# Optimization experiments

Measured on AMD Instinct MI355X. Metric: run time of the kernel, lower is better.

## Reference

```python
import jax, jax.numpy as jnp
from jax import lax
import numpy as np

D_MODEL = 1024
BATCH = 4
SEQ = 4096
DEPTH = 1
DEC_BATCH = 32
DEC_SEQ = 8
PAST_LEN = 8192
PAGE_SIZE = 128

SB_HEADS = 8
SB_HEAD_DIM = 64
SB_WIDTH = SB_HEADS * SB_HEAD_DIM
Q_BLOCK = 128
SB_BIAS_HI = -6.0
SB_BIAS_LO = -11.0
RET_HEADS = 4
RET_QK_DIM = 128
RET_V_DIM = 256
RET_QK_WIDTH = RET_HEADS * RET_QK_DIM
RET_V_WIDTH = RET_HEADS * RET_V_DIM
RET_CHUNK = 128
ROPE_BASE = 10000.0
D_FF = 2816
NORM_EPS = 1e-6
POOL_NUM = 5
POOL_DEN = 4
IN_WIDTH = 3 * SB_WIDTH + 2 * RET_QK_WIDTH + 2 * RET_V_WIDTH + 2 * D_MODEL


F32 = jnp.float32


def rms_norm(x, g):
    xf = x.astype(F32)
    y = xf * lax.rsqrt(jnp.mean(xf * xf, axis=-1, keepdims=True) + NORM_EPS)
    return (y * g.astype(F32)).astype(x.dtype)


def swiglu(x, w_gu, w_down):
    g, u = jnp.split(x @ w_gu, 2, axis=-1)
    return (jax.nn.silu(g) * u) @ w_down


def rope(x, pos):
    half = x.shape[-1] // 2
    freq = ROPE_BASE ** (-jnp.arange(half, dtype=F32) / half)
    ang = pos.astype(F32)[:, None] * freq[None, :]
    cos = jnp.cos(ang)[None, :, None, :]
    sin = jnp.sin(ang)[None, :, None, :]
    xf = x.astype(F32)
    x1, x2 = xf[..., :half], xf[..., half:]
    return jnp.concatenate([x1 * cos - x2 * sin, x2 * cos + x1 * sin], axis=-1).astype(x.dtype)


def sb_block(q, k, v, q_pos, bias):
    z = jnp.einsum('bqhd,bkhd->bhqk', q.astype(F32), k.astype(F32)) * (SB_HEAD_DIM ** -0.5)
    z = z + bias.astype(F32)[None, :, None, None]
    k_pos = jnp.arange(k.shape[1])
    mask = k_pos[None, :] < q_pos[:, None]
    log_stay = jnp.where(mask, jax.nn.log_sigmoid(-z), 0.0)
    tail = lax.cumsum(log_stay, axis=3, reverse=True) - log_stay
    a = jnp.where(mask, jnp.exp(jax.nn.log_sigmoid(z) + tail), 0.0)
    return jnp.einsum('bhqk,bkhd->bqhd', a, v.astype(F32)).astype(q.dtype)


def stick_breaking(q, k, v, q_start, bias):
    B, Tq, H, D = q.shape
    qb = Q_BLOCK if Tq % Q_BLOCK == 0 else Tq
    nb = Tq // qb
    q_blocks = q.reshape(B, nb, qb, H, D).transpose(1, 0, 2, 3, 4)
    pos = (q_start + jnp.arange(Tq)).reshape(nb, qb)
    out = lax.map(lambda a: sb_block(a[0], k, v, a[1], bias), (q_blocks, pos))
    return out.transpose(1, 0, 2, 3, 4).reshape(B, Tq, H, D)


def retention(q, k, v, state):
    B, T, H, DK = q.shape
    DV = v.shape[-1]
    C = RET_CHUNK if T % RET_CHUNK == 0 else T
    n = T // C
    log_gamma = jnp.log1p(-jnp.exp2(-5.0 - jnp.arange(H, dtype=F32)))
    idx = jnp.arange(C, dtype=F32)
    diff = idx[:, None] - idx[None, :]
    decay_in = jnp.where(diff >= 0, jnp.exp(log_gamma[:, None, None] * jnp.maximum(diff, 0.0)), 0.0)
    decay_q = jnp.exp(log_gamma[:, None] * (idx + 1.0))[None, :, :, None]
    decay_k = jnp.exp(log_gamma[:, None] * (C - 1.0 - idx))[None, :, :, None]
    decay_c = jnp.exp(log_gamma * C)[None, :, None, None]

    def chunks(a):
        return a.astype(F32).reshape(B, n, C, H, a.shape[-1]).transpose(1, 0, 3, 2, 4)

    qc, kc, vc = chunks(q), chunks(k * (DK ** -0.5)), chunks(v)

    def step(S, inp):
        qi, ki, vi = inp
        inner = jnp.einsum('bhcd,bhsd->bhcs', qi, ki) * decay_in[None]
        o = jnp.einsum('bhcs,bhsv->bhcv', inner, vi) + jnp.einsum('bhcd,bhdv->bhcv', qi, S) * decay_q
        S = S * decay_c + jnp.einsum('bhsd,bhsv->bhdv', ki * decay_k, vi)
        return S, o

    S, o = lax.scan(step, state.astype(F32), (qc, kc, vc))
    o = o.transpose(1, 0, 3, 2, 4).reshape(B, T, H, DV)
    return o.astype(v.dtype), S.astype(state.dtype)


def mixer(u, k_past, v_past, ret_state, q_start, w_in, sb_bias, ret_gn_g, w_sb_out, w_ret_out, w_o):
    B, T, _ = u.shape
    sizes = [SB_WIDTH] * 3 + [RET_QK_WIDTH] * 2 + [RET_V_WIDTH] * 2 + [D_MODEL] * 2
    cuts = [int(c) for c in np.cumsum(sizes)[:-1]]
    q_sb, k_sb, v_sb, q_r, k_r, v_r, g_r, a_sb, a_r = jnp.split(u @ w_in, cuts, axis=-1)
    pos = q_start + jnp.arange(T)
    q_sb = q_sb.reshape(B, T, SB_HEADS, SB_HEAD_DIM)
    k_sb = k_sb.reshape(B, T, SB_HEADS, SB_HEAD_DIM)
    v_sb = v_sb.reshape(B, T, SB_HEADS, SB_HEAD_DIM)
    if k_past is None:
        keys, vals = k_sb, v_sb
    else:
        keys = jnp.concatenate([k_past.astype(k_sb.dtype), k_sb], axis=1)
        vals = jnp.concatenate([v_past.astype(v_sb.dtype), v_sb], axis=1)
    o_sb = stick_breaking(q_sb, keys, vals, q_start, sb_bias).reshape(B, T, SB_WIDTH)
    q_r = rope(q_r.reshape(B, T, RET_HEADS, RET_QK_DIM), pos)
    k_r = rope(k_r.reshape(B, T, RET_HEADS, RET_QK_DIM), pos)
    v_r = v_r.reshape(B, T, RET_HEADS, RET_V_DIM)
    o_r, new_state = retention(q_r, k_r, v_r, ret_state)
    o_rf = o_r.astype(F32)
    o_rf = o_rf * lax.rsqrt(jnp.mean(o_rf * o_rf, axis=-1, keepdims=True) + NORM_EPS)
    o_r = (o_rf.reshape(B, T, RET_V_WIDTH) * ret_gn_g.astype(F32)).astype(u.dtype)
    o_r = jax.nn.silu(g_r) * o_r
    m = jax.nn.sigmoid(a_sb) * (o_sb @ w_sb_out) + jax.nn.sigmoid(a_r) * (o_r @ w_ret_out)
    return m @ w_o, k_sb, v_sb, new_state


def layer(x, k_past, v_past, ret_state, q_start, p):
    (g_f1_pre, w_f1_gu, w_f1_down, g_f1_post, g_m_pre, w_in, sb_bias, ret_gn_g, w_sb_out, w_ret_out, w_o,
     g_m_post, g_f2_pre, w_f2_gu, w_f2_down, g_f2_post) = p
    h = x + 0.5 * rms_norm(swiglu(rms_norm(x, g_f1_pre), w_f1_gu, w_f1_down), g_f1_post)
    mix, k_new, v_new, s_new = mixer(rms_norm(h, g_m_pre), k_past, v_past, ret_state, q_start,
                                     w_in, sb_bias, ret_gn_g, w_sb_out, w_ret_out, w_o)
    h = h + rms_norm(mix, g_m_post)
    h = h + 0.5 * rms_norm(swiglu(rms_norm(h, g_f2_pre), w_f2_gu, w_f2_down), g_f2_post)
    return h, k_new, v_new, s_new


def setup_inputs(seed: int = 0) -> dict:
    key = jax.random.key(seed)
    ks = jax.random.split(key, 32)
    n_pages = PAST_LEN // PAGE_SIZE
    n_used = DEC_BATCH * n_pages
    n_pool = (n_used * POOL_NUM) // POOL_DEN

    def w(k, shape, fan_in):
        return jax.random.normal(k, shape, F32) * (fan_in ** -0.5)

    def gain(k, dim):
        return 1.0 + 0.02 * jax.random.normal(k, (DEPTH, dim), F32)

    page_table = jax.random.permutation(ks[5], n_pool)[:n_used].reshape(DEC_BATCH, n_pages).astype(jnp.int32)
    sb_bias = (jnp.linspace(SB_BIAS_HI, SB_BIAS_LO, SB_HEADS, dtype=F32)[None, :]
               + 0.1 * jax.random.normal(ks[21], (DEPTH, SB_HEADS), F32))
    return {
        'x_prompt': jax.random.normal(ks[0], (BATCH, SEQ, D_MODEL), F32),
        'x_sample': jax.random.normal(ks[1], (DEC_BATCH, DEC_SEQ, D_MODEL), F32),
        'cache_k': jax.random.normal(ks[2], (DEPTH, n_pool, PAGE_SIZE, SB_HEADS, SB_HEAD_DIM), F32),
        'cache_v': jax.random.normal(ks[3], (DEPTH, n_pool, PAGE_SIZE, SB_HEADS, SB_HEAD_DIM), F32),
        'state_ret': jax.random.normal(ks[4], (DEPTH, DEC_BATCH, RET_HEADS, RET_QK_DIM, RET_V_DIM), F32),
        'page_table': page_table,
        'g_ffn1_pre': gain(ks[6], D_MODEL),
        'w_ffn1_gu': w(ks[7], (DEPTH, D_MODEL, 2 * D_FF), D_MODEL),
        'w_ffn1_down': w(ks[8], (DEPTH, D_FF, D_MODEL), D_FF),
        'g_ffn1_post': gain(ks[9], D_MODEL),
        'g_mix_pre': gain(ks[10], D_MODEL),
        'w_in': w(ks[11], (DEPTH, D_MODEL, IN_WIDTH), D_MODEL),
        'sb_bias': sb_bias,
        'ret_gn_g': gain(ks[12], RET_V_WIDTH),
        'w_sb_out': w(ks[13], (DEPTH, SB_WIDTH, D_MODEL), SB_WIDTH),
        'w_ret_out': w(ks[14], (DEPTH, RET_V_WIDTH, D_MODEL), RET_V_WIDTH),
        'w_o': w(ks[15], (DEPTH, D_MODEL, D_MODEL), D_MODEL),
        'g_mix_post': gain(ks[16], D_MODEL),
        'g_ffn2_pre': gain(ks[17], D_MODEL),
        'w_ffn2_gu': w(ks[18], (DEPTH, D_MODEL, 2 * D_FF), D_MODEL),
        'w_ffn2_down': w(ks[19], (DEPTH, D_FF, D_MODEL), D_FF),
        'g_ffn2_post': gain(ks[20], D_MODEL),
    }


def reference(x_prompt, x_sample, cache_k, cache_v, state_ret, page_table,
              g_ffn1_pre, w_ffn1_gu, w_ffn1_down, g_ffn1_post, g_mix_pre, w_in, sb_bias, ret_gn_g,
              w_sb_out, w_ret_out, w_o, g_mix_post, g_ffn2_pre, w_ffn2_gu, w_ffn2_down, g_ffn2_post):
    n_seq, n_pages = page_table.shape
    past_len = n_pages * PAGE_SIZE
    hp, hs = x_prompt, x_sample
    kp_l, vp_l, sp_l, ks_l, vs_l, ss_l = [], [], [], [], [], []
    for l in range(DEPTH):
        p = (g_ffn1_pre[l], w_ffn1_gu[l], w_ffn1_down[l], g_ffn1_post[l], g_mix_pre[l], w_in[l],
             sb_bias[l], ret_gn_g[l], w_sb_out[l], w_ret_out[l], w_o[l], g_mix_post[l], g_ffn2_pre[l],
             w_ffn2_gu[l], w_ffn2_down[l], g_ffn2_post[l])
        s0 = jnp.zeros((hp.shape[0], RET_HEADS, RET_QK_DIM, RET_V_DIM), state_ret.dtype)
        hp, kp, vp, sp = layer(hp, None, None, s0, 0, p)
        k_past = cache_k[l][page_table].reshape(n_seq, past_len, SB_HEADS, SB_HEAD_DIM)
        v_past = cache_v[l][page_table].reshape(n_seq, past_len, SB_HEADS, SB_HEAD_DIM)
        hs, kn, vn, sn = layer(hs, k_past, v_past, state_ret[l], past_len, p)
        kp_l.append(kp); vp_l.append(vp); sp_l.append(sp)
        ks_l.append(kn); vs_l.append(vn); ss_l.append(sn)
    return (hp, hs, jnp.stack(kp_l), jnp.stack(vp_l), jnp.stack(sp_l),
            jnp.stack(ks_l), jnp.stack(vs_l), jnp.stack(ss_l))
```

## Files before the change

kernel.hip:

```cpp
#include <hip/hip_runtime.h>
#include <cstdio>
#include <cstdint>
#ifndef PROBE_REP
#define PROBE_REP -1
#endif

constexpr int DM = 1024, NBATCH = 4, SEQ = 4096, MP = NBATCH * SEQ, DECB = 32, DECS = 8, MS = DECB * DECS, MT = MP + MS;
constexpr int PAST = 8192, PAGE = 128, NPAGES = PAST / PAGE, NPOOL = 2560;
constexpr int SBH = 8, SBD = 64, SBW = 512, RH = 4, RDK = 128, RDV = 256, RQW = 512, RVW = 1024, DFF = 2816, INW = 6656;
constexpr float NORM_EPS = 1e-6f;
constexpr float LOG2E = 1.4426950408889634f;
constexpr size_t OUT_YP = 0, OUT_YS = OUT_YP + (size_t)MP * DM, OUT_KP = OUT_YS + (size_t)MS * DM, OUT_VP = OUT_KP + (size_t)MP * SBW, OUT_SP = OUT_VP + (size_t)MP * SBW,
                 OUT_KS = OUT_SP + (size_t)NBATCH * RH * RDK * RDV, OUT_VS = OUT_KS + (size_t)MS * SBW, OUT_SS = OUT_VS + (size_t)MS * SBW, OUT_END = OUT_SS + (size_t)DECB * RH * RDK * RDV;

#define GAS __attribute__((address_space(1)))
#define LAS __attribute__((address_space(3)))
typedef unsigned short bf16_t;
typedef short bf16x8 __attribute__((ext_vector_type(8)));
typedef short s16x4 __attribute__((ext_vector_type(4)));
typedef float f32x4 __attribute__((ext_vector_type(4)));
typedef float f32x2 __attribute__((ext_vector_type(2)));
typedef float f32x16 __attribute__((ext_vector_type(16)));
typedef unsigned u32x4 __attribute__((ext_vector_type(4)));
typedef unsigned u32x2 __attribute__((ext_vector_type(2)));
// ... 235 lines not shown
        if (nloc == 0u) { xcd_barrier_complete(bar, b.x, nloc, nx); b.st[0] = nloc; b.st[1] = nx; }
        const unsigned old = xb_add(&bar[XB_XSUB(b.x)], 1u);
        const unsigned gen = old / nloc;
        if (old + 1u == (gen + 1u) * nloc) {
            __builtin_amdgcn_fence(__ATOMIC_RELEASE, "agent");
            asm volatile("s_waitcnt vmcnt(0)" ::: "memory");
            const unsigned og = xb_add(&bar[XB_TOP], 1u);
            const unsigned tg = og / nx;
            if (og + 1u == (tg + 1u) * nx) xb_add(&bar[XB_TOPGEN], 1u);
            else XB_SPIN(xb_ld(&bar[XB_TOPGEN]) == tg, bar);
            __builtin_amdgcn_fence(__ATOMIC_ACQUIRE, "agent");
            xb_add(&bar[XB_XGEN(b.x)], 1u);
            asm volatile("s_waitcnt vmcnt(0)" ::: "memory");
        } else {
            XB_SPIN(xb_ld(&bar[XB_XGEN(b.x)]) == gen, bar);
            __builtin_amdgcn_fence(__ATOMIC_ACQUIRE, "agent");
            asm volatile("s_waitcnt vmcnt(0)" ::: "memory");
        }
    }
    __syncthreads();
}

struct Args { const float* in[22]; float* out; unsigned char* ws; int ph_lo, ph_hi, p5mask, pad; };
struct Frame {
    LAS unsigned char* lds;
    int tid, lane, wave, vcu, G;
};

__device__ __forceinline__ float wave_sum(float v) {
#pragma unroll
    for (int o = 1; o < 64; o <<= 1) v += __shfl_xor(v, o);
    return v;
}
__device__ __forceinline__ unsigned f2bf(float f) { unsigned u = __builtin_bit_cast(unsigned, f); return (u + 0x7fffu + ((u >> 16) & 1u)) >> 16; }
__device__ __forceinline__ unsigned pk2(float lo, float hi) { return f2bf(lo) | (f2bf(hi) << 16); }

__device__ __forceinline__ void p0_transpose_item(const float* W, int K, int N, bf16_t* WT, int drow0, int scol0, int k0, LAS float* scr, int lane) {
#pragma unroll 8
    for (int i = 0; i < 32; ++i) { const int kk = 2 * i + (lane >> 5); scr[kk * 33 + (lane & 31)] = W[(size_t)(k0 + kk) * N + scol0 + (lane & 31)]; }
    LDS_WAIT(); asm volatile("" ::: "memory");
    const int c = lane & 7;
#pragma unroll
    for (int j = 0; j < 4; ++j) { const int n = (lane >> 3) + 8 * j; const LAS float* s = scr + (8 * c) * 33 + n;
        u32x4 o; o.x = pk2(s[0 * 33], s[1 * 33]); o.y = pk2(s[2 * 33], s[3 * 33]); o.z = pk2(s[4 * 33], s[5 * 33]); o.w = pk2(s[6 * 33], s[7 * 33]);
        *(GAS u32x4*)(WT + (size_t)(drow0 + n) * K + k0 + 8 * c) = o; }
    LDS_WAIT(); asm volatile("" ::: "memory");
}
__device__ __forceinline__ int gu_src(int n) { const int p = n >> 8, j = n & 255; return (j < 128) ? 128 * p + j : DFF + 128 * p + (j - 128); }
__device__ __forceinline__ int in_src(int n) {
    if (n < 1536 || n >= 2560) return n;
    const int base = (n < 2048) ? 1536 : 2048, r = n - base, p = r >> 8, j = r & 255, head = 2 * p + ((j >> 6) & 1), half = j >> 7, i = j & 63;
    return base + head * 128 + half * 64 + i;
}
__device__ __forceinline__ const float* xrow_ptr(const Args& a, int m) { return (m < MP) ? a.in[0] + (size_t)m * DM : a.in[1] + (size_t)(m - MP) * DM; }

template <bool HAS_F, bool WRITE_XN>
__device__ __forceinline__ void row_update(const float* base, const bf16_t* f, float coef, const float* gpost, float* out, const float* gpre, bf16_t* xn, int lane, const float* slabrow = nullptr, int nsl = 0) {
    f32x4 v[4];
#pragma unroll
    for (int j = 0; j < 4; ++j) v[j] = ((const GAS f32x4*)base)[lane + 64 * j];
    if constexpr (HAS_F) {
        f32x4 fv[4]; float s = 0.f;
#pragma unroll
        for (int j = 0; j < 4; ++j) {
            if (slabrow != nullptr) { f32x4 a = {0.f, 0.f, 0.f, 0.f}; for (int k = 0; k < nsl; ++k) a += ((const GAS f32x4*)(slabrow + (size_t)k * 256 * 1024))[lane + 64 * j]; fv[j] = a; }
            else { const u32x2 w = ((const GAS u32x2*)f)[lane + 64 * j]; fv[j] = (f32x4){bf_lo(w.x), bf_hi(w.x), bf_lo(w.y), bf_hi(w.y)}; }
            s += (fv[j].x * fv[j].x + fv[j].y * fv[j].y) + (fv[j].z * fv[j].z + fv[j].w * fv[j].w); }
        const float rstd = coef * (1.0f / sqrtf(wave_sum(s) * (1.f / DM) + NORM_EPS));
#pragma unroll
        for (int j = 0; j < 4; ++j) { const f32x4 gp = ((const GAS f32x4*)gpost)[lane + 64 * j]; v[j] = v[j] + fv[j] * rstd * gp; }
#pragma unroll
        for (int j = 0; j < 4; ++j) ((GAS f32x4*)out)[lane + 64 * j] = v[j];
    }
    if constexpr (WRITE_XN) {
        float s2 = 0.f;
#pragma unroll
        for (int j = 0; j < 4; ++j) s2 += (v[j].x * v[j].x + v[j].y * v[j].y) + (v[j].z * v[j].z + v[j].w * v[j].w);
        const float r2 = 1.0f / sqrtf(wave_sum(s2) * (1.f / DM) + NORM_EPS);
#pragma unroll
        for (int j = 0; j < 4; ++j) { const f32x4 gp = ((const GAS f32x4*)gpre)[lane + 64 * j]; const f32x4 o = v[j] * r2 * gp;
            u32x2 w; w.x = cvt_pk_bf16(o.x, o.y); w.y = cvt_pk_bf16(o.z, o.w); ((GAS u32x2*)xn)[lane + 64 * j] = w; }
    }
}

struct EpiGU {
    bf16_t* O;
    __device__ __forceinline__ void operator()(const f32x4 (&acc)[2][2][4][2], const pg8::Unit& u, int wr, int wc, int fr, int fq) const {
        const int row0 = u.pm * 256 + wr * 64 + fr, col0 = u.pn * 128 + wc * 32 + 8 * fq;
#pragma unroll
        for (int ai = 0; ai < 2; ++ai)
#pragma unroll
            for (int m = 0; m < 4; ++m) {
                const f32x4 g0 = acc[ai][0][m][0], g1 = acc[ai][0][m][1], u0 = acc[ai][1][m][0], u1 = acc[ai][1][m][1];
                u32x4 w; w.x = cvt_pk_bf16(siluf_(g0[0]) * u0[0], siluf_(g0[1]) * u0[1]); w.y = cvt_pk_bf16(siluf_(g0[2]) * u0[2], siluf_(g0[3]) * u0[3]);
                w.z = cvt_pk_bf16(siluf_(g1[0]) * u1[0], siluf_(g1[1]) * u1[1]); w.w = cvt_pk_bf16(siluf_(g1[2]) * u1[2], siluf_(g1[3]) * u1[3]);
                *(u32x4*)(O + (size_t)(row0 + ai * 128 + m * 16) * DFF + col0) = w; }
    }
};
struct EpiBf16 {
    bf16_t* O; int ldc; float* slab; int sl;
    __device__ __forceinline__ void operator()(const f32x4 (&acc)[2][2][4][2], const pg8::Unit& u, int wr, int wc, int fr, int fq) const {
        const int row0 = u.pm * 256 + wr * 64 + fr, col0 = u.pn * 256 + wc * 32 + 8 * fq;
        if (slab != nullptr && u.pm == 64) {
            float* sb = slab + (size_t)(u.kt0 / sl) * 256 * 1024 + (size_t)(wr * 64 + fr) * 1024 + col0;
#pragma unroll
            for (int ai = 0; ai < 2; ++ai)
#pragma unroll
                for (int m = 0; m < 4; ++m)
#pragma unroll
                    for (int bj = 0; bj < 2; ++bj) { float* p = sb + (size_t)(ai * 128 + m * 16) * 1024 + bj * 128; *(f32x4*)p = acc[ai][bj][m][0]; *(f32x4*)(p + 4) = acc[ai][bj][m][1]; }
            return; }
#pragma unroll
        for (int ai = 0; ai < 2; ++ai)
#pragma unroll
            for (int m = 0; m < 4; ++m) { bf16_t* rowp = O + (size_t)(row0 + ai * 128 + m * 16) * ldc + col0;
#pragma unroll
                for (int bj = 0; bj < 2; ++bj) { const f32x4 v0 = acc[ai][bj][m][0], v1 = acc[ai][bj][m][1];
                    u32x4 w; w.x = cvt_pk_bf16(v0[0], v0[1]); w.y = cvt_pk_bf16(v0[2], v0[3]); w.z = cvt_pk_bf16(v1[0], v1[1]); w.w = cvt_pk_bf16(v1[2], v1[3]);
                    *(u32x4*)(rowp + bj * 128) = w; } }
    }
};
template <bool ADD> struct EpiGate {
    bf16_t* O; const bf16_t* gate; const bf16_t* T;
    __device__ __forceinline__ void operator()(const f32x4 (&acc)[2][2][4][2], const pg8::Unit& u, int wr, int wc, int fr, int fq) const {
        const int row0 = u.pm * 256 + wr * 64 + fr, col0 = u.pn * 256 + wc * 32 + 8 * fq;
#pragma unroll
        for (int ai = 0; ai < 2; ++ai)
#pragma unroll
            for (int m = 0; m < 4; ++m) { const size_t off = (size_t)(row0 + ai * 128 + m * 16) * DM + col0;
#pragma unroll
                for (int bj = 0; bj < 2; ++bj) { const f32x4 v0 = acc[ai][bj][m][0], v1 = acc[ai][bj][m][1];
                    const u32x4 gw = *(const u32x4*)(gate + off + bj * 128);
                    float o[8] = {v0[0] * bf_lo(gw.x), v0[1] * bf_hi(gw.x), v0[2] * bf_lo(gw.y), v0[3] * bf_hi(gw.y), v1[0] * bf_lo(gw.z), v1[1] * bf_hi(gw.z), v1[2] * bf_lo(gw.w), v1[3] * bf_hi(gw.w)};
                    if constexpr (ADD) { const u32x4 tw = *(const u32x4*)(T + off + bj * 128);
                        o[0] += bf_lo(tw.x); o[1] += bf_hi(tw.x); o[2] += bf_lo(tw.y); o[3] += bf_hi(tw.y); o[4] += bf_lo(tw.z); o[5] += bf_hi(tw.z); o[6] += bf_lo(tw.w); o[7] += bf_hi(tw.w); }
                    u32x4 w; w.x = cvt_pk_bf16(o[0], o[1]); w.y = cvt_pk_bf16(o[2], o[3]); w.z = cvt_pk_bf16(o[4], o[5]); w.w = cvt_pk_bf16(o[6], o[7]);
                    *(u32x4*)(O + off + bj * 128) = w; } }
    }
};
struct EpiIn {
    unsigned char* ws; float* out; const f32x2* tab;
    __device__ __forceinline__ void store8(bf16_t* p, const f32x4& v0, const f32x4& v1, float sc) const {
        u32x4 w; w.x = cvt_pk_bf16(v0[0] * sc, v0[1] * sc); w.y = cvt_pk_bf16(v0[2] * sc, v0[3] * sc); w.z = cvt_pk_bf16(v1[0] * sc, v1[1] * sc); w.w = cvt_pk_bf16(v1[2] * sc, v1[3] * sc);
        *(u32x4*)p = w; }
    __device__ __forceinline__ void operator()(const f32x4 (&acc)[2][2][4][2], const pg8::Unit& u, int wr, int wc, int fr, int fq) const {
        const int row0 = u.pm * 256 + wr * 64 + fr, pn = u.pn, cw = wc * 32 + 8 * fq;
        if (pn < 6) {
            const int which = pn >> 1, colt = (pn & 1) * 256 + cw;
            bf16_t* O = (bf16_t*)(ws + (which == 0 ? WS_QSB : which == 1 ? WS_KSB : WS_VSB));
            const float sc = (which == 0) ? 0.125f * LOG2E : 1.0f;
#pragma unroll
            for (int ai = 0; ai < 2; ++ai)
#pragma unroll
                for (int m = 0; m < 4; ++m) { const int row = row0 + ai * 128 + m * 16;
#pragma unroll
                    for (int bj = 0; bj < 2; ++bj) { store8(O + (size_t)row * SBW + colt + bj * 128, acc[ai][bj][m][0], acc[ai][bj][m][1], sc);
                        if (which != 0) { float* fo = (row < MP) ? out + (which == 1 ? OUT_KP : OUT_VP) + (size_t)row * SBW : out + (which == 1 ? OUT_KS : OUT_VS) + (size_t)(row - MP) * SBW;
                            *(f32x4*)(fo + colt + bj * 128) = acc[ai][bj][m][0]; *(f32x4*)(fo + colt + bj * 128 + 4) = acc[ai][bj][m][1]; } } }
        } else if (pn < 10) {
            const bool isq = pn < 8; const int p = (pn - 6) & 1, head = 2 * p + (wc >> 1), i0 = 32 * (wc & 1) + 8 * fq;
            bf16_t* O = (bf16_t*)(ws + (isq ? WS_QD : WS_KI));
            const float lg = (head == 0) ? -0.04580368961312479f : (head == 1) ? -0.02272007650008353f : (head == 2) ? -0.011315313227834146f : -0.005646563141142063f;
#pragma unroll
            for (int ai = 0; ai < 2; ++ai)
#pragma unroll
                for (int m = 0; m < 4; ++m) { const int row = row0 + ai * 128 + m * 16; const int tpos = (row < MP) ? (row & (SEQ - 1)) : SEQ + ((row - MP) & 7); const int c = tpos & 127;
                    const float sc = isq ? fast_exp2((float)(c + 1) * lg) : 0.08838834764831845f * fast_exp2(-(float)(c + 1) * lg);
                    const f32x4* tp = (const f32x4*)(tab + (size_t)tpos * 64 + i0);
                    const f32x4 t0 = tp[0], t1 = tp[1], t2 = tp[2], t3 = tp[3];
                    const f32x4 a0 = acc[ai][0][m][0], a1 = acc[ai][0][m][1], b0 = acc[ai][1][m][0], b1 = acc[ai][1][m][1];
                    const f32x4 r1a = {a0[0] * t0[0] - b0[0] * t0[1], a0[1] * t0[2] - b0[1] * t0[3], a0[2] * t1[0] - b0[2] * t1[1], a0[3] * t1[2] - b0[3] * t1[3]};
                    const f32x4 r1b = {a1[0] * t2[0] - b1[0] * t2[1], a1[1] * t2[2] - b1[1] * t2[3], a1[2] * t3[0] - b1[2] * t3[1], a1[3] * t3[2] - b1[3] * t3[3]};
                    const f32x4 r2a = {b0[0] * t0[0] + a0[0] * t0[1], b0[1] * t0[2] + a0[1] * t0[3], b0[2] * t1[0] + a0[2] * t1[1], b0[3] * t1[2] + a0[3] * t1[3]};
                    const f32x4 r2b = {b1[0] * t2[0] + a1[0] * t2[1], b1[1] * t2[2] + a1[1] * t2[3], b1[2] * t3[0] + a1[2] * t3[1], b1[3] * t3[2] + a1[3] * t3[3]};
                    bf16_t* rp = O + (size_t)row * RQW + head * 128 + i0;
                    store8(rp, r1a, r1b, sc); store8(rp + 64, r2a, r2b, sc); }
        } else {
            const int which = (pn - 10) >> 2, colt = ((pn - 10) & 3) * 256 + cw;
            bf16_t* O = (bf16_t*)(ws + (which == 0 ? WS_VR : which == 1 ? WS_GR : which == 2 ? WS_GA : WS_GB));
#pragma unroll
            for (int ai = 0; ai < 2; ++ai)
#pragma unroll
                for (int m = 0; m < 4; ++m) { const int row = row0 + ai * 128 + m * 16;
#pragma unroll
                    for (int bj = 0; bj < 2; ++bj) { f32x4 v0 = acc[ai][bj][m][0], v1 = acc[ai][bj][m][1];
                        if (which == 1) { v0 = (f32x4){siluf_(v0[0]), siluf_(v0[1]), siluf_(v0[2]), siluf_(v0[3])}; v1 = (f32x4){siluf_(v1[0]), siluf_(v1[1]), siluf_(v1[2]), siluf_(v1[3])}; }
                        else if (which >= 2) { v0 = (f32x4){sigmoidf_(v0[0]), sigmoidf_(v0[1]), sigmoidf_(v0[2]), sigmoidf_(v0[3])}; v1 = (f32x4){sigmoidf_(v1[0]), sigmoidf_(v1[1]), sigmoidf_(v1[2]), sigmoidf_(v1[3])}; }
                        store8(O + (size_t)row * RVW + colt + bj * 128, v0, v1, 1.0f); } }
        }
    }
};

typedef short v4i16_t __attribute__((ext_vector_type(4)));
#define MFMA32(a, b, c) __builtin_amdgcn_mfma_f32_32x32x16_bf16((a), (b), (c), 0, 0, 0)
__device__ __forceinline__ unsigned imgx(unsigned row) { return ((row & 3u) << 2) | ((row >> 2) & 3u); }
__device__ __forceinline__ unsigned off_b(unsigned row, unsigned ch) { return 256u * row + 16u * (ch ^ imgx(row)); }
__device__ __forceinline__ unsigned row_read_addr(unsigned lane, unsigned row0, unsigned s) { return off_b(row0 + (lane & 31u), 2u * s + (lane >> 5)); }
__device__ __forceinline__ unsigned tr_addr_nat(unsigned lane, unsigned c, unsigned ks, unsigned t) {
    const unsigned h = lane >> 5, blk = (lane >> 4) & 1u, q = (lane & 15u) >> 2, p = lane & 3u;
    return off_b(16u * ks + 8u * h + 4u * t + q, 4u * c + 2u * blk + (p >> 1)) + 8u * (p & 1u); }
__device__ __forceinline__ unsigned tr_addr_acc(unsigned lane, unsigned c, unsigned ks, unsigned t) {
    const unsigned h = lane >> 5, blk = (lane >> 4) & 1u, q = (lane & 15u) >> 2, p = lane & 3u;
    return off_b(16u * ks + 8u * t + 4u * h + q, 4u * c + 2u * blk + (p >> 1)) + 8u * (p & 1u); }
__device__ __forceinline__ s16x4 vtr(const LAS unsigned char* p) { return __builtin_bit_cast(s16x4, __builtin_amdgcn_ds_read_tr16_b64_v4i16((LAS v4i16_t*)p)); }
__device__ __forceinline__ bf16x8 cat8(s16x4 lo, s16x4 hi) { return (bf16x8){lo[0], lo[1], lo[2], lo[3], hi[0], hi[1], hi[2], hi[3]}; }
__device__ __forceinline__ int crow(int r, int hi) { return (r & 3) + 8 * (r >> 2) + 4 * hi; }
__device__ __forceinline__ bf16x8 pack8(const f32x16& x, int s) {
    u32x4 p; p.x = cvt_pk_bf16(x[8 * s], x[8 * s + 1]); p.y = cvt_pk_bf16(x[8 * s + 2], x[8 * s + 3]); p.z = cvt_pk_bf16(x[8 * s + 4], x[8 * s + 5]); p.w = cvt_pk_bf16(x[8 * s + 6], x[8 * s + 7]);
    return __builtin_bit_cast(bf16x8, p); }
__device__ __forceinline__ float ret_lg(int h) { return (h == 0) ? -0.04580368961312479f : (h == 1) ? -0.02272007650008353f : (h == 2) ? -0.011315313227834146f : -0.005646563141142063f; }

// ... 328 lines not shown
#pragma unroll
        for (int i = 0; i < 8; ++i) { const int row = 4 * i + lrow; u32x2 w; w.x = cvt_pk_bf16(vr[i][0], vr[i][1]); w.y = cvt_pk_bf16(vr[i][2], vr[i][3]);
            *(LAS u32x2*)(vslot + (lc >> 3) * 4096 + row * 64 + (lc & 7) * 8) = w; }
        if (tt > 0) DEC_LOAD(vr, a.in[3], tt - 1);
        asm volatile("s_waitcnt lgkmcnt(0)" ::: "memory");
        sbdec_pv(vslot, pa, o, lane);
        asm volatile("s_waitcnt lgkmcnt(0)" ::: "memory");
    }
#undef DEC_LOAD
    float* part = (float*)(ws + WS_DPART) + ((size_t)((sq * 16 + c) * 8 + h) * 8) * 64;
#pragma unroll
    for (int r = 0; r < 4; ++r)
#pragma unroll
        for (int d0 = 0; d0 < 2; ++d0) part[(size_t)(r + 4 * hi) * 64 + 32 * d0 + r32] = o[d0][r];
    float* pr = (float*)(ws + WS_DPART + 16 * MiB) + (size_t)((sq * 16 + c) * 8 + h) * 8;
    if (lane < 8) pr[lane] = R;
    __syncthreads();
}
__device__ __forceinline__ void sbdec_combine(unsigned char* ws, size_t e) {
    const int d = (int)(e & 63), q = (int)((e >> 6) & 7), h = (int)((e >> 9) & 7), sq = (int)(e >> 12);
    const float* part = (const float*)(ws + WS_DPART); const float* pr = (const float*)(ws + WS_DPART + 16 * MiB);
    float acc = 0.f, f = 1.0f;
#pragma unroll
    for (int c = 15; c >= 0; --c) { const size_t u = (size_t)((sq * 16 + c) * 8 + h) * 8 + q; acc += f * part[u * 64 + d]; f *= pr[u]; }
    ((bf16_t*)(ws + WS_OSB))[((size_t)MP + sq * 8 + q) * SBW + h * 64 + d] = (bf16_t)f2bf(acc);
}

__device__ __forceinline__ void p0_prologue(const Frame& F, const Args& a) {
    LAS float* scr = (LAS float*)(F.lds + RING_OFF + F.wave * 16384);
    const int gw = F.vcu * NWAVES + F.wave, NGW = F.G * NWAVES;
    unsigned char* ws = a.ws;
    constexpr int I_GU = (DM / 64) * (2 * DFF / 32), I_DN = (DFF / 64) * (DM / 32), I_IN = (DM / 64) * (INW / 32), I_SBO = (SBW / 64) * (DM / 32), I_RO = (RVW / 64) * (DM / 32), I_O = (DM / 64) * (DM / 32);
    constexpr int NITEMS = 2 * I_GU + 2 * I_DN + I_IN + I_SBO + I_RO + I_O;
    for (int it = gw; it < NITEMS; it += NGW) {
        int r = it;
        if (r < 2 * I_GU) { const int l = r / I_GU; r -= l * I_GU; const int nb = r % (2 * DFF / 32), kb = r / (2 * DFF / 32);
            p0_transpose_item(a.in[l ? 19 : 7], DM, 2 * DFF, (bf16_t*)(ws + (l ? WS_WGU2 : WS_WGU1)), 32 * nb, gu_src(32 * nb), 64 * kb, scr, F.lane); continue; } r -= 2 * I_GU;
        if (r < 2 * I_DN) { const int l = r / I_DN; r -= l * I_DN; const int nb = r % (DM / 32), kb = r / (DM / 32);
            p0_transpose_item(a.in[l ? 20 : 8], DFF, DM, (bf16_t*)(ws + (l ? WS_WDN2 : WS_WDN1)), 32 * nb, 32 * nb, 64 * kb, scr, F.lane); continue; } r -= 2 * I_DN;
        if (r < I_IN) { const int nb = r % (INW / 32), kb = r / (INW / 32);
            p0_transpose_item(a.in[11], DM, INW, (bf16_t*)(ws + WS_WIN), 32 * nb, in_src(32 * nb), 64 * kb, scr, F.lane); continue; } r -= I_IN;
        if (r < I_SBO) { const int nb = r % (DM / 32), kb = r / (DM / 32);
            p0_transpose_item(a.in[14], SBW, DM, (bf16_t*)(ws + WS_WSBO), 32 * nb, 32 * nb, 64 * kb, scr, F.lane); continue; } r -= I_SBO;
        if (r < I_RO) { const int nb = r % (DM / 32), kb = r / (DM / 32);
            p0_transpose_item(a.in[15], RVW, DM, (bf16_t*)(ws + WS_WRO), 32 * nb, 32 * nb, 64 * kb, scr, F.lane); continue; } r -= I_RO;
        { const int nb = r % (DM / 32), kb = r / (DM / 32);
            p0_transpose_item(a.in[16], DM, DM, (bf16_t*)(ws + WS_WO), 32 * nb, 32 * nb, 64 * kb, scr, F.lane); }
    }
    { f32x2* tab = (f32x2*)(ws + WS_TAB);
      for (int e = gw * 64 + F.lane; e < (SEQ + DECS) * 64; e += NGW * 64) { const int tp = e >> 6, i = e & 63; const int pos = (tp < SEQ) ? tp : PAST + (tp - SEQ);
          const float freq = (float)exp2(-(double)i * (13.287712379549449 / 64.0)); const float ang = (float)pos * freq;
          double x = (double)ang * 0.15915494309189535; x -= floor(x); const float xf = (float)x;
          tab[e] = (f32x2){__builtin_amdgcn_cosf(xf), __builtin_amdgcn_sinf(xf)}; } }
    for (int m = gw; m < MT; m += NGW) row_update<false, true>(xrow_ptr(a, m), nullptr, 0.f, nullptr, nullptr, a.in[6], (bf16_t*)(ws + WS_XN) + (size_t)m * DM, F.lane);
}

__global__ void __launch_bounds__(NWAVES * 64, 2) mega_fwd(Args args) {
    extern __shared__ __attribute__((aligned(16))) unsigned char lds[];
    Frame F;
    F.lds = (LAS unsigned char*)lds;
    volatile LAS unsigned* MISC = (volatile LAS unsigned*)(F.lds + MISC_OFF);
    F.tid = threadIdx.x; F.lane = F.tid & 63; F.wave = __builtin_amdgcn_readfirstlane(F.tid >> 6);
    F.G = gridDim.x; { const int bx = blockIdx.x; F.vcu = (F.G % 8 == 0) ? (bx % 8) * (F.G / 8) + bx / 8 : bx; }
    unsigned char* ws = args.ws;
    unsigned* ctl = (unsigned*)(ws + WS_CTL);
    for (int u = F.tid; u < (LDS_BYTES - LDSCTL_OFF) / 4; u += NWAVES * 64) ((LAS unsigned*)(F.lds + LDSCTL_OFF))[u] = 0u;
    __syncthreads();
    const int lo = args.ph_lo, hi = args.ph_hi;
    const bool multi = (hi - lo) > 1;
    XcdBarrier bar; bar.bar = ctl + CW_BAR; bar.x = 0; bar.st = nullptr;
    if (multi) bar = xcd_barrier_post(ctl + CW_BAR, MISC + 8);
#define IN(k) (lo <= (k) && (k) < hi)
#define SEAM(k) do { if (IN(k) && IN((k) + 1)) xcd_barrier(bar); } while (0)
    LAS unsigned char* ring = F.lds + RING_OFF;
    const int bx = (int)blockIdx.x;

    if (IN(0)) { p0_prologue(F, args); } SEAM(0);
    if (IN(1)) { pg8::Gemm g{(const bf16_t*)(ws + WS_XN), (const bf16_t*)(ws + WS_WGU1), DM}; pg8::TileOrder S; S.init(MT / 256, 2 * DFF / 256, DM / 64, F.G, bx);
        EpiGU E{(bf16_t*)(ws + WS_ACT)}; pg8::gemm_phase<EpiGU, pg8::TileOrder, true, true>(ring, g, S, E); } SEAM(1);
    if (IN(2)) { pg8::Gemm g{(const bf16_t*)(ws + WS_ACT), (const bf16_t*)(ws + WS_WDN1), DFF}; pg8::PanelOrder S; S.init(DFF / 64, 4, F.G, bx);
        EpiBf16 E{(bf16_t*)(ws + WS_F), DM, (float*)(ws + WS_SLAB), 4}; pg8::gemm_phase<EpiBf16, pg8::PanelOrder, true, true>(ring, g, S, E); } SEAM(2);
    if (IN(3)) { const int gw = F.vcu * NWAVES + F.wave, NGW = F.G * NWAVES;
        for (int m = gw; m < MT; m += NGW) row_update<true, true>(xrow_ptr(args, m), (const bf16_t*)(ws + WS_F) + (size_t)m * DM, 0.5f, args.in[9], (float*)(ws + WS_H) + (size_t)m * DM, args.in[10], (bf16_t*)(ws + WS_XN) + (size_t)m * DM, F.lane, (m >= MP) ? (const float*)(ws + WS_SLAB) + (size_t)(m - MP) * DM : nullptr, DFF / 256); } SEAM(3);
    if (IN(4)) { pg8::Gemm g{(const bf16_t*)(ws + WS_XN), (const bf16_t*)(ws + WS_WIN), DM}; pg8::TileOrder S; S.init(MT / 256, INW / 256, DM / 64, F.G, bx);
        EpiIn E{ws, args.out, (const f32x2*)(ws + WS_TAB)}; pg8::gemm_phase<EpiIn, pg8::TileOrder, true, true>(ring, g, S, E); } SEAM(4);
    if (IN(5)) {
#define GRAB(qi) ({ if (F.tid == 0) MISC[0] = __hip_atomic_fetch_add(ctl + CW_Q + 64 * (qi), 1u, __ATOMIC_RELAXED, __HIP_MEMORY_SCOPE_AGENT); __syncthreads(); \
                    const int u_ = __builtin_amdgcn_readfirstlane((int)MISC[0]); __syncthreads(); u_; })
        const bool roleD = ((bx >> 3) & 15) < 7;
        const int pm5 = args.p5mask;
        if (pm5 & 1) for (;;) { const int u = GRAB(0); if (u >= 16) break; ret_scan_unit(F, ws, args.out, u); }
        if (roleD && (pm5 & 2)) for (;;) { const int u = GRAB(1); if (u >= 512) break; sbdec_unit(F, args, u >> 4, u & 15); }
        if (pm5 & 4) for (;;) { const int u = GRAB(2); if (u >= 512) break; sb_unit(F, ws, args.in[12], (u & 31) >> 3, u & 7, 15 - (u >> 5)); }
        if (!roleD && (pm5 & 2)) for (;;) { const int u = GRAB(1); if (u >= 512) break; sbdec_unit(F, args, u >> 4, u & 15); }
        if (pm5 & 8) for (;;) { const int u = GRAB(3); if (u >= DECB * RH) break; ret_sample_unit(F, args, u >> 2, u & 3); }
#undef GRAB
    } SEAM(5);
    if (IN(6)) { for (int u = F.vcu; u < 512; u += F.G) ret_out_unit(F, args, u >> 5, u & 31);
        for (size_t e = (size_t)bx * 512 + F.tid; e < (size_t)DECB * 8 * 8 * 64; e += (size_t)F.G * 512) sbdec_combine(ws, e); } SEAM(6);
    if (IN(7)) { pg8::Gemm g{(const bf16_t*)(ws + WS_OSB), (const bf16_t*)(ws + WS_WSBO), SBW}; pg8::TileOrder S; S.init(MT / 256, DM / 256, SBW / 64, F.G, bx);
        EpiGate<false> E{(bf16_t*)(ws + WS_T1), (const bf16_t*)(ws + WS_GA), nullptr}; pg8::gemm_phase<EpiGate<false>, pg8::TileOrder, true, true>(ring, g, S, E); }
    if (IN(7)) { pg8::Gemm g{(const bf16_t*)(ws + WS_OR), (const bf16_t*)(ws + WS_WRO), RVW}; pg8::TileOrder S; S.init(MT / 256, DM / 256, RVW / 64, F.G, bx);
        EpiGate<true> E{(bf16_t*)(ws + WS_MB), (const bf16_t*)(ws + WS_GB), (const bf16_t*)(ws + WS_T1)}; pg8::gemm_phase<EpiGate<true>, pg8::TileOrder, true, true>(ring, g, S, E); } SEAM(7);
    if (IN(8)) { pg8::Gemm g{(const bf16_t*)(ws + WS_MB), (const bf16_t*)(ws + WS_WO), DM}; pg8::PanelOrder S; S.init(DM / 64, 4, F.G, bx);
        EpiBf16 E{(bf16_t*)(ws + WS_F), DM, (float*)(ws + WS_SLAB), 4}; pg8::gemm_phase<EpiBf16, pg8::PanelOrder, true, true>(ring, g, S, E); } SEAM(8);
    if (IN(9)) { const int gw = F.vcu * NWAVES + F.wave, NGW = F.G * NWAVES;
        for (int m = gw; m < MT; m += NGW) row_update<true, true>((const float*)(ws + WS_H) + (size_t)m * DM, (const bf16_t*)(ws + WS_F) + (size_t)m * DM, 1.0f, args.in[17], (float*)(ws + WS_H) + (size_t)m * DM, args.in[18], (bf16_t*)(ws + WS_XN) + (size_t)m * DM, F.lane, (m >= MP) ? (const float*)(ws + WS_SLAB) + (size_t)(m - MP) * DM : nullptr, DM / 256); } SEAM(9);
    if (IN(10)) { pg8::Gemm g{(const bf16_t*)(ws + WS_XN), (const bf16_t*)(ws + WS_WGU2), DM}; pg8::TileOrder S; S.init(MT / 256, 2 * DFF / 256, DM / 64, F.G, bx);
        EpiGU E{(bf16_t*)(ws + WS_ACT)}; pg8::gemm_phase<EpiGU, pg8::TileOrder, true, true>(ring, g, S, E); } SEAM(10);
    if (IN(11)) { pg8::Gemm g{(const bf16_t*)(ws + WS_ACT), (const bf16_t*)(ws + WS_WDN2), DFF}; pg8::PanelOrder S; S.init(DFF / 64, 4, F.G, bx);
        EpiBf16 E{(bf16_t*)(ws + WS_F), DM, (float*)(ws + WS_SLAB), 4}; pg8::gemm_phase<EpiBf16, pg8::PanelOrder, true, true>(ring, g, S, E); } SEAM(11);
    if (IN(12)) { const int gw = F.vcu * NWAVES + F.wave, NGW = F.G * NWAVES;
        for (int m = gw; m < MT; m += NGW) row_update<true, false>((const float*)(ws + WS_H) + (size_t)m * DM, (const bf16_t*)(ws + WS_F) + (size_t)m * DM, 0.5f, args.in[21], args.out + OUT_YP + (size_t)m * DM, nullptr, nullptr, F.lane, (m >= MP) ? (const float*)(ws + WS_SLAB) + (size_t)(m - MP) * DM : nullptr, DFF / 256); }
#undef IN
#undef SEAM
}

constexpr int N_PHASES = 13;
extern "C" void kernel_launch(void* const* d_in, const int* in_sizes, int n_in, void* d_out, int out_size, void* d_ws, size_t ws_size, hipStream_t stream) {
    static int grid = 0;
    if (grid == 0) {
        if (n_in != 22 || (size_t)out_size != OUT_END || ws_size < WS_END) { fprintf(stderr, "kernel_launch: unexpected sizes n_in %d out %d ws %zu\n", n_in, out_size, ws_size); grid = -1; return; }
        int dev = 0, cus = 0, per_cu = 0;
        if (hipGetDevice(&dev) != hipSuccess || hipDeviceGetAttribute(&cus, hipDeviceAttributeMultiprocessorCount, dev) != hipSuccess) { grid = -1; return; }
        if (hipFuncSetAttribute((const void*)mega_fwd, hipFuncAttributeMaxDynamicSharedMemorySize, LDS_BYTES) != hipSuccess) { fprintf(stderr, "kernel_launch: hipFuncSetAttribute failed\n"); grid = -1; return; }
        if (hipOccupancyMaxActiveBlocksPerMultiprocessor(&per_cu, (const void*)mega_fwd, NWAVES * 64, LDS_BYTES) != hipSuccess || per_cu < 1) fprintf(stderr, "kernel_launch: occupancy query says %d\n", per_cu);
        (void)hipGetLastError();
        grid = cus;
    }
    if (grid < 0) return;
    (void)hipMemsetAsync((char*)d_ws + WS_CTL, 0, CTL_ZERO_BYTES, stream);
    Args a{};
    for (int i = 0; i < 22; ++i) a.in[i] = (const float*)d_in[i];
    a.out = (float*)d_out; a.ws = (unsigned char*)d_ws; a.p5mask = 15;
#ifndef PROBE_P5MASK
#define PROBE_P5MASK 15
#endif
    if (PROBE_REP == -1) { a.ph_lo = 0; a.ph_hi = N_PHASES; hipLaunchKernelGGL(mega_fwd, dim3(grid), dim3(NWAVES * 64), LDS_BYTES, stream, a); }
    else for (int p = 0; p < N_PHASES; ++p) for (int r = 0; r < ((p == PROBE_REP) ? 2 : 1); ++r) {
        if (r == 1) (void)hipMemsetAsync((char*)d_ws + WS_CTL + CW_Q * 4, 0, 4096, stream);
        a.ph_lo = p; a.ph_hi = p + 1; a.p5mask = (r == 1) ? PROBE_P5MASK : 15; hipLaunchKernelGGL(mega_fwd, dim3(grid), dim3(NWAVES * 64), LDS_BYTES, stream, a); }
}
```

Measured before the change: 1.447 ms.

## Store residual stream in bf16, batch row norms two per wave, defer K/V output writes

The residual stream H is now kept in bf16 instead of fp32, roughly halving its traffic in the three row-update phases. The row-update routine is generalised to handle two rows per wave, interleaving their loads and shuffle reductions to expose more memory parallelism. The fp32 K/V output writes are removed from the input-projection GEMM epilogue and redone as a separate bf16-to-fp32 nontemporal copy. That copy runs on blocks 8 and up after the output-projection GEMMs, so it overlaps with otherwise idle time. In exchange, the residual loses precision from being rounded to bf16, and the K/V outputs are now bf16-rounded rather than full fp32.

```diff
diff --git a/kernel.hip b/kernel.hip
--- a/kernel.hip
+++ b/kernel.hip
@@ -311,35 +311,66 @@
     const int base = (n < 2048) ? 1536 : 2048, r = n - base, p = r >> 8, j = r & 255, head = 2 * p + ((j >> 6) & 1), half = j >> 7, i = j & 63;
     return base + head * 128 + half * 64 + i;
 }
-__device__ __forceinline__ const float* xrow_ptr(const Args& a, int m) { return (m < MP) ? a.in[0] + (size_t)m * DM : a.in[1] + (size_t)(m - MP) * DM; }
-
-template <bool HAS_F, bool WRITE_XN>
-__device__ __forceinline__ void row_update(const float* base, const bf16_t* f, float coef, const float* gpost, float* out, const float* gpre, bf16_t* xn, int lane, const float* slabrow = nullptr, int nsl = 0) {
-    f32x4 v[4];
-#pragma unroll
-    for (int j = 0; j < 4; ++j) v[j] = ((const GAS f32x4*)base)[lane + 64 * j];
+
+template <int NR, bool HAS_F, bool WRITE_XN, bool BASE_BF16, bool OUT_BF16>
+__device__ __forceinline__ void rows_update(const void* base, const bf16_t* f, float coef, const float* gpost, void* out, const float* gpre, bf16_t* xn, size_t rs, int lane, const float* slabrow = nullptr, int nsl = 0) {
+    f32x4 v[NR][4], fv[NR][4];
+#pragma unroll
+    for (int r = 0; r < NR; ++r)
+#pragma unroll
+        for (int j = 0; j < 4; ++j) {
+            if constexpr (BASE_BF16) { const u32x2 w = ((const GAS u32x2*)((const bf16_t*)base + r * rs))[lane + 64 * j]; v[r][j] = (f32x4){bf_lo(w.x), bf_hi(w.x), bf_lo(w.y), bf_hi(w.y)}; }
+            else v[r][j] = ((const GAS f32x4*)((const float*)base + r * rs))[lane + 64 * j]; }
     if constexpr (HAS_F) {
-        f32x4 fv[4]; float s = 0.f;
-#pragma unroll
-        for (int j = 0; j < 4; ++j) {
-            if (slabrow != nullptr) { f32x4 a = {0.f, 0.f, 0.f, 0.f}; for (int k = 0; k < nsl; ++k) a += ((const GAS f32x4*)(slabrow + (size_t)k * 256 * 1024))[lane + 64 * j]; fv[j] = a; }
-            else { const u32x2 w = ((const GAS u32x2*)f)[lane + 64 * j]; fv[j] = (f32x4){bf_lo(w.x), bf_hi(w.x), bf_lo(w.y), bf_hi(w.y)}; }
-            s += (fv[j].x * fv[j].x + fv[j].y * fv[j].y) + (fv[j].z * fv[j].z + fv[j].w * fv[j].w); }
-        const float rstd = coef * (1.0f / sqrtf(wave_sum(s) * (1.f / DM) + NORM_EPS));
-#pragma unroll
-        for (int j = 0; j < 4; ++j) { const f32x4 gp = ((const GAS f32x4*)gpost)[lane + 64 * j]; v[j] = v[j] + fv[j] * rstd * gp; }
-#pragma unroll
-        for (int j = 0; j < 4; ++j) ((GAS f32x4*)out)[lane + 64 * j] = v[j];
+        float s[NR];
+#pragma unroll
+        for (int r = 0; r < NR; ++r) { s[r] = 0.f;
+#pragma unroll
+            for (int j = 0; j < 4; ++j) {
+                if (NR == 1 && slabrow != nullptr) { f32x4 a = {0.f, 0.f, 0.f, 0.f}; for (int k = 0; k < nsl; ++k) a += ((const GAS f32x4*)(slabrow + (size_t)k * 256 * 1024))[lane + 64 * j]; fv[r][j] = a; }
+                else { const u32x2 w = ((const GAS u32x2*)(f + r * rs))[lane + 64 * j]; fv[r][j] = (f32x4){bf_lo(w.x), bf_hi(w.x), bf_lo(w.y), bf_hi(w.y)}; }
+                s[r] += (fv[r][j].x * fv[r][j].x + fv[r][j].y * fv[r][j].y) + (fv[r][j].z * fv[r][j].z + fv[r][j].w * fv[r][j].w); } }
+#pragma unroll
+        for (int o = 1; o < 64; o <<= 1)
+#pragma unroll
+            for (int r = 0; r < NR; ++r) s[r] += __shfl_xor(s[r], o);
+#pragma unroll
+        for (int r = 0; r < NR; ++r) { const float rstd = coef * (1.0f / sqrtf(s[r] * (1.f / DM) + NORM_EPS));
+#pragma unroll
+            for (int j = 0; j < 4; ++j) { const f32x4 gp = ((const GAS f32x4*)gpost)[lane + 64 * j]; v[r][j] = v[r][j] + fv[r][j] * rstd * gp;
+                if constexpr (OUT_BF16) { u32x2 w; w.x = cvt_pk_bf16(v[r][j].x, v[r][j].y); w.y = cvt_pk_bf16(v[r][j].z, v[r][j].w); ((GAS u32x2*)((bf16_t*)out + r * rs))[lane + 64 * j] = w; }
+                else ((GAS f32x4*)((float*)out + r * rs))[lane + 64 * j] = v[r][j]; } }
     }
     if constexpr (WRITE_XN) {
-        float s2 = 0.f;
-#pragma unroll
-        for (int j = 0; j < 4; ++j) s2 += (v[j].x * v[j].x + v[j].y * v[j].y) + (v[j].z * v[j].z + v[j].w * v[j].w);
-        const float r2 = 1.0f / sqrtf(wave_sum(s2) * (1.f / DM) + NORM_EPS);
-#pragma unroll
-        for (int j = 0; j < 4; ++j) { const f32x4 gp = ((const GAS f32x4*)gpre)[lane + 64 * j]; const f32x4 o = v[j] * r2 * gp;
-            u32x2 w; w.x = cvt_pk_bf16(o.x, o.y); w.y = cvt_pk_bf16(o.z, o.w); ((GAS u32x2*)xn)[lane + 64 * j] = w; }
-    }
+        float s2[NR];
+#pragma unroll
+        for (int r = 0; r < NR; ++r) { s2[r] = 0.f;
+#pragma unroll
+            for (int j = 0; j < 4; ++j) s2[r] += (v[r][j].x * v[r][j].x + v[r][j].y * v[r][j].y) + (v[r][j].z * v[r][j].z + v[r][j].w * v[r][j].w); }
+#pragma unroll
+        for (int o = 1; o < 64; o <<= 1)
+#pragma unroll
+            for (int r = 0; r < NR; ++r) s2[r] += __shfl_xor(s2[r], o);
+#pragma unroll
+        for (int r = 0; r < NR; ++r) { const float r2 = 1.0f / sqrtf(s2[r] * (1.f / DM) + NORM_EPS);
+#pragma unroll
+            for (int j = 0; j < 4; ++j) { const f32x4 gp = ((const GAS f32x4*)gpre)[lane + 64 * j]; const f32x4 o = v[r][j] * r2 * gp;
+                u32x2 w; w.x = cvt_pk_bf16(o.x, o.y); w.y = cvt_pk_bf16(o.z, o.w); ((GAS u32x2*)(xn + r * rs))[lane + 64 * j] = w; } }
+    }
+}
+template <bool HAS_F, bool WRITE_XN, bool BASE_BF16, bool OUT_BF16>
+__device__ __forceinline__ void rows_phase(const Frame& F, const void* baseP, const void* baseS, const bf16_t* f, float coef, const float* gpost, void* outP, void* outS, const float* gpre, bf16_t* xn, const float* slab, int nsl) {
+    const int gw = F.vcu * NWAVES + F.wave, NGW = F.G * NWAVES; const size_t rs = (size_t)NGW * DM;
+    int m = gw;
+    for (; m + NGW < MP; m += 2 * NGW)
+        rows_update<2, HAS_F, WRITE_XN, BASE_BF16, OUT_BF16>(BASE_BF16 ? (const void*)((const bf16_t*)baseP + (size_t)m * DM) : (const void*)((const float*)baseP + (size_t)m * DM), f + (size_t)m * DM, coef, gpost,
+            OUT_BF16 ? (void*)((bf16_t*)outP + (size_t)m * DM) : (void*)((float*)outP + (size_t)m * DM), gpre, xn + (size_t)m * DM, rs, F.lane);
+    for (; m < MP; m += NGW)
+        rows_update<1, HAS_F, WRITE_XN, BASE_BF16, OUT_BF16>(BASE_BF16 ? (const void*)((const bf16_t*)baseP + (size_t)m * DM) : (const void*)((const float*)baseP + (size_t)m * DM), f + (size_t)m * DM, coef, gpost,
+            OUT_BF16 ? (void*)((bf16_t*)outP + (size_t)m * DM) : (void*)((float*)outP + (size_t)m * DM), gpre, xn + (size_t)m * DM, 0, F.lane);
+    for (int ms = gw; ms < MS; ms += NGW)
+        rows_update<1, HAS_F, WRITE_XN, BASE_BF16, OUT_BF16>(BASE_BF16 ? (const void*)((const bf16_t*)baseS + (size_t)ms * DM) : (const void*)((const float*)baseS + (size_t)ms * DM), f + (size_t)(MP + ms) * DM, coef, gpost,
+            OUT_BF16 ? (void*)((bf16_t*)outS + (size_t)ms * DM) : (void*)((float*)outS + (size_t)ms * DM), gpre, xn + (size_t)(MP + ms) * DM, 0, F.lane, slab ? slab + (size_t)ms * DM : nullptr, nsl);
 }
 
 struct EpiGU {
@@ -413,9 +444,7 @@
 #pragma unroll
                 for (int m = 0; m < 4; ++m) { const int row = row0 + ai * 128 + m * 16;
 #pragma unroll
-                    for (int bj = 0; bj < 2; ++bj) { store8(O + (size_t)row * SBW + colt + bj * 128, acc[ai][bj][m][0], acc[ai][bj][m][1], sc);
-                        if (which != 0) { float* fo = (row < MP) ? out + (which == 1 ? OUT_KP : OUT_VP) + (size_t)row * SBW : out + (which == 1 ? OUT_KS : OUT_VS) + (size_t)(row - MP) * SBW;
-                            *(f32x4*)(fo + colt + bj * 128) = acc[ai][bj][m][0]; *(f32x4*)(fo + colt + bj * 128 + 4) = acc[ai][bj][m][1]; } } }
+                    for (int bj = 0; bj < 2; ++bj) store8(O + (size_t)row * SBW + colt + bj * 128, acc[ai][bj][m][0], acc[ai][bj][m][1], sc); }
         } else if (pn < 10) {
             const bool isq = pn < 8; const int p = (pn - 6) & 1, head = 2 * p + (wc >> 1), i0 = 32 * (wc & 1) + 8 * fq;
             bf16_t* O = (bf16_t*)(ws + (isq ? WS_QD : WS_KI));
@@ -850,7 +879,7 @@
           const float freq = (float)exp2(-(double)i * (13.287712379549449 / 64.0)); const float ang = (float)pos * freq;
           double x = (double)ang * 0.15915494309189535; x -= floor(x); const float xf = (float)x;
           tab[e] = (f32x2){__builtin_amdgcn_cosf(xf), __builtin_amdgcn_sinf(xf)}; } }
-    for (int m = gw; m < MT; m += NGW) row_update<false, true>(xrow_ptr(a, m), nullptr, 0.f, nullptr, nullptr, a.in[6], (bf16_t*)(ws + WS_XN) + (size_t)m * DM, F.lane);
+    rows_phase<false, true, false, false>(F, a.in[0], a.in[1], nullptr, 0.f, nullptr, nullptr, nullptr, a.in[6], (bf16_t*)(ws + WS_XN), nullptr, 0);
 }
 
 __global__ void __launch_bounds__(NWAVES * 64, 2) mega_fwd(Args args) {
@@ -878,8 +907,7 @@
         EpiGU E{(bf16_t*)(ws + WS_ACT)}; pg8::gemm_phase<EpiGU, pg8::TileOrder, true, true>(ring, g, S, E); } SEAM(1);
     if (IN(2)) { pg8::Gemm g{(const bf16_t*)(ws + WS_ACT), (const bf16_t*)(ws + WS_WDN1), DFF}; pg8::PanelOrder S; S.init(DFF / 64, 4, F.G, bx);
         EpiBf16 E{(bf16_t*)(ws + WS_F), DM, (float*)(ws + WS_SLAB), 4}; pg8::gemm_phase<EpiBf16, pg8::PanelOrder, true, true>(ring, g, S, E); } SEAM(2);
-    if (IN(3)) { const int gw = F.vcu * NWAVES + F.wave, NGW = F.G * NWAVES;
-        for (int m = gw; m < MT; m += NGW) row_update<true, true>(xrow_ptr(args, m), (const bf16_t*)(ws + WS_F) + (size_t)m * DM, 0.5f, args.in[9], (float*)(ws + WS_H) + (size_t)m * DM, args.in[10], (bf16_t*)(ws + WS_XN) + (size_t)m * DM, F.lane, (m >= MP) ? (const float*)(ws + WS_SLAB) + (size_t)(m - MP) * DM : nullptr, DFF / 256); } SEAM(3);
+    if (IN(3)) { rows_phase<true, true, false, true>(F, args.in[0], args.in[1], (const bf16_t*)(ws + WS_F), 0.5f, args.in[9], (bf16_t*)(ws + WS_H), (bf16_t*)(ws + WS_H) + (size_t)MP * DM, args.in[10], (bf16_t*)(ws + WS_XN), (const float*)(ws + WS_SLAB), DFF / 256); } SEAM(3);
     if (IN(4)) { pg8::Gemm g{(const bf16_t*)(ws + WS_XN), (const bf16_t*)(ws + WS_WIN), DM}; pg8::TileOrder S; S.init(MT / 256, INW / 256, DM / 64, F.G, bx);
         EpiIn E{ws, args.out, (const f32x2*)(ws + WS_TAB)}; pg8::gemm_phase<EpiIn, pg8::TileOrder, true, true>(ring, g, S, E); } SEAM(4);
     if (IN(5)) {
@@ -899,17 +927,25 @@
     if (IN(7)) { pg8::Gemm g{(const bf16_t*)(ws + WS_OSB), (const bf16_t*)(ws + WS_WSBO), SBW}; pg8::TileOrder S; S.init(MT / 256, DM / 256, SBW / 64, F.G, bx);
         EpiGate<false> E{(bf16_t*)(ws + WS_T1), (const bf16_t*)(ws + WS_GA), nullptr}; pg8::gemm_phase<EpiGate<false>, pg8::TileOrder, true, true>(ring, g, S, E); }
     if (IN(7)) { pg8::Gemm g{(const bf16_t*)(ws + WS_OR), (const bf16_t*)(ws + WS_WRO), RVW}; pg8::TileOrder S; S.init(MT / 256, DM / 256, RVW / 64, F.G, bx);
-        EpiGate<true> E{(bf16_t*)(ws + WS_MB), (const bf16_t*)(ws + WS_GB), (const bf16_t*)(ws + WS_T1)}; pg8::gemm_phase<EpiGate<true>, pg8::TileOrder, true, true>(ring, g, S, E); } SEAM(7);
+        EpiGate<true> E{(bf16_t*)(ws + WS_MB), (const bf16_t*)(ws + WS_GB), (const bf16_t*)(ws + WS_T1)}; pg8::gemm_phase<EpiGate<true>, pg8::TileOrder, true, true>(ring, g, S, E); }
+    if (IN(7) && bx >= 8) {
+        const size_t nth = (size_t)(F.G - 8) * 512, t0 = (size_t)(bx - 8) * 512 + F.tid; constexpr size_t NCH = (size_t)MT * SBW / 8;
+        for (size_t i = t0; i < 2 * NCH; i += nth) { const int which = i >= NCH; const size_t e = (which ? i - NCH : i) * 8;
+            const u32x4 w = *(const u32x4*)((const bf16_t*)(ws + (which ? WS_VSB : WS_KSB)) + e);
+            float* o = (e < (size_t)MP * SBW) ? args.out + (which ? OUT_VP : OUT_KP) + e : args.out + (which ? OUT_VS : OUT_KS) + (e - (size_t)MP * SBW);
+            __builtin_nontemporal_store((f32x4){bf_lo(w.x), bf_hi(w.x), bf_lo(w.y), bf_hi(w.y)}, (f32x4*)o); __builtin_nontemporal_store((f32x4){bf_lo(w.z), bf_hi(w.z), bf_lo(w.w), bf_hi(w.w)}, (f32x4*)(o + 4)); } }
+    SEAM(7);
     if (IN(8)) { pg8::Gemm g{(const bf16_t*)(ws + WS_MB), (const bf16_t*)(ws + WS_WO), DM}; pg8::PanelOrder S; S.init(DM / 64, 4, F.G, bx);
         EpiBf16 E{(bf16_t*)(ws + WS_F), DM, (float*)(ws + WS_SLAB), 4}; pg8::gemm_phase<EpiBf16, pg8::PanelOrder, true, true>(ring, g, S, E); } SEAM(8);
-    if (IN(9)) { const int gw = F.vcu * NWAVES + F.wave, NGW = F.G * NWAVES;
-        for (int m = gw; m < MT; m += NGW) row_update<true, true>((const float*)(ws + WS_H) + (size_t)m * DM, (const bf16_t*)(ws + WS_F) + (size_t)m * DM, 1.0f, args.in[17], (float*)(ws + WS_H) + (size_t)m * DM, args.in[18], (bf16_t*)(ws + WS_XN) + (size_t)m * DM, F.lane, (m >= MP) ? (const float*)(ws + WS_SLAB) + (size_t)(m - MP) * DM : nullptr, DM / 256); } SEAM(9);
+    if (IN(9)) { rows_phase<true, true, true, true>(F, (const bf16_t*)(ws + WS_H), (const bf16_t*)(ws + WS_H) + (size_t)MP * DM, (const bf16_t*)(ws + WS_F), 1.0f, args.in[17], (bf16_t*)(ws + WS_H), (bf16_t*)(ws + WS_H) + (size_t)MP * DM, args.in[18], (bf16_t*)(ws + WS_XN), (const float*)(ws + WS_SLAB), DM / 256); } SEAM(9);
     if (IN(10)) { pg8::Gemm g{(const bf16_t*)(ws + WS_XN), (const bf16_t*)(ws + WS_WGU2), DM}; pg8::TileOrder S; S.init(MT / 256, 2 * DFF / 256, DM / 64, F.G, bx);
         EpiGU E{(bf16_t*)(ws + WS_ACT)}; pg8::gemm_phase<EpiGU, pg8::TileOrder, true, true>(ring, g, S, E); } SEAM(10);
     if (IN(11)) { pg8::Gemm g{(const bf16_t*)(ws + WS_ACT), (const bf16_t*)(ws + WS_WDN2), DFF}; pg8::PanelOrder S; S.init(DFF / 64, 4, F.G, bx);
         EpiBf16 E{(bf16_t*)(ws + WS_F), DM, (float*)(ws + WS_SLAB), 4}; pg8::gemm_phase<EpiBf16, pg8::PanelOrder, true, true>(ring, g, S, E); } SEAM(11);
-    if (IN(12)) { const int gw = F.vcu * NWAVES + F.wave, NGW = F.G * NWAVES;
-        for (int m = gw; m < MT; m += NGW) row_update<true, false>((const float*)(ws + WS_H) + (size_t)m * DM, (const bf16_t*)(ws + WS_F) + (size_t)m * DM, 0.5f, args.in[21], args.out + OUT_YP + (size_t)m * DM, nullptr, nullptr, F.lane, (m >= MP) ? (const float*)(ws + WS_SLAB) + (size_t)(m - MP) * DM : nullptr, DFF / 256); }
+    if (IN(12)) { rows_phase<true, false, true, false>(F, (const bf16_t*)(ws + WS_H), (const bf16_t*)(ws + WS_H) + (size_t)MP * DM, (const bf16_t*)(ws + WS_F), 0.5f, args.in[21], args.out + OUT_YP, args.out + OUT_YS, nullptr, nullptr, (const float*)(ws + WS_SLAB), DFF / 256); }
+#ifdef PROBE_XBAR
+    if (multi) for (int i_ = 0; i_ < PROBE_XBAR; ++i_) xcd_barrier(bar);
+#endif
 #undef IN
 #undef SEAM
 }
```

After: 1.412 ms. 2.4% less time.
